# Kernel tuning notes

Hardware: AMD Instinct MI355X
Metric: run time of the kernel (lower is better)

## Reference

```python
"""Hybrid decoder trunk: DEPTH layers with parallel head groups (Hymba-style).

Each layer: RMSNorm -> ONE combined input projection whose columns are split into
  [diff-attention q | k | v | RG-LRU x-branch | RG-LRU gate-branch]
  head group A: causal differential attention (4 heads, partial rotary on first 1/4 of head dims)
  head group B: Griffin recurrent block (width-4 causal depthwise conv -> RG-LRU scan, times GeLU gate)
  group outputs concatenated -> ONE output projection -> residual add.
Then RMSNorm -> squared-ReLU MLP -> residual add, then a Gemma-3n style per-layer
input embedding: sigmoid(gate(RMSNorm(h))) * (p[l] @ W) added to the residual.
Final RMSNorm.

Inputs: x (BATCH, SEQ, D_MODEL) f32, p (DEPTH, BATCH, SEQ, 256) f32,
positions (BATCH, SEQ) int32, stacked per-layer weights with leading DEPTH axis.
Output: (BATCH, SEQ, D_MODEL).
"""
import math
import jax, jax.numpy as jnp
from jax import lax

D_MODEL = 1024
BATCH = 16
SEQ = 2048
DEPTH = 4

ATTN_WIDTH = D_MODEL // 2
RNN_WIDTH = D_MODEL - ATTN_WIDTH
DIFF_HEAD_DIM = 64
N_DIFF_HEADS = ATTN_WIDTH // (2 * DIFF_HEAD_DIM)
V_HEAD_DIM = 2 * DIFF_HEAD_DIM
ROT_DIM = DIFF_HEAD_DIM // 4
ROPE_THETA = 500000.0
LRU_BLOCK = 64
N_LRU_BLOCKS = RNN_WIDTH // LRU_BLOCK
CONV_WIDTH = 4
LRU_C = 8.0
D_FF = 4 * D_MODEL
PLE_DIM = 256
Q_BLOCK = 128
EPS = 1e-6
IN_WIDTH = 3 * ATTN_WIDTH + 2 * RNN_WIDTH


def rms_norm(x, g):
    xf = x.astype(jnp.float32)
    y = xf * lax.rsqrt(jnp.mean(xf * xf, axis=-1, keepdims=True) + EPS)
    return (y * g.astype(jnp.float32)).astype(x.dtype)


def partial_rope(x, positions):
    half = ROT_DIM // 2
    inv_freq = ROPE_THETA ** (-jnp.arange(half, dtype=jnp.float32) * 2.0 / ROT_DIM)
    ang = positions.astype(jnp.float32)[..., None] * inv_freq
    cos = jnp.cos(ang)[:, :, None, None, :]
    sin = jnp.sin(ang)[:, :, None, None, :]
    xr = x[..., :ROT_DIM].astype(jnp.float32)
    x1, x2 = xr[..., :half], xr[..., half:]
    rot = jnp.concatenate([x1 * cos - x2 * sin, x2 * cos + x1 * sin], axis=-1)
    return jnp.concatenate([rot.astype(x.dtype), x[..., ROT_DIM:]], axis=-1)


def diff_attention(q, k, v, lam):
    B, S = q.shape[0], q.shape[1]
    nb = S // Q_BLOCK
    scale = DIFF_HEAD_DIM ** -0.5
    qb = q.reshape(B, nb, Q_BLOCK, N_DIFF_HEADS, 2, DIFF_HEAD_DIM).transpose(1, 0, 2, 3, 4, 5)
    q_idx = jnp.arange(S).reshape(nb, Q_BLOCK)
    k_idx = jnp.arange(S)

    def block(args):
        q_blk, qi = args
        s = jnp.einsum('bqhcd,bkhcd->bhcqk', q_blk, k).astype(jnp.float32) * scale
        mask = qi[:, None] >= k_idx[None, :]
        s = jnp.where(mask, s, -jnp.inf)
        pr = jax.nn.softmax(s, axis=-1)
        attn = pr[:, :, 0] - lam * pr[:, :, 1]
        return jnp.einsum('bhqk,bkhe->bqhe', attn.astype(v.dtype), v)

    out = lax.map(block, (qb, q_idx))
    return out.transpose(1, 0, 2, 3, 4).reshape(B, S, N_DIFF_HEADS, V_HEAD_DIM)


def causal_depthwise_conv(x, w, b):
    y = lax.conv_general_dilated(
        x, w[:, None, :].astype(x.dtype), window_strides=(1,),
        padding=[(CONV_WIDTH - 1, 0)],
        dimension_numbers=('NWC', 'WIO', 'NWC'),
        feature_group_count=x.shape[-1])
    return y + b


def rg_lru(x, w_a, b_a, w_x, b_x, lam_param):
    B, S, _ = x.shape
    xb = x.reshape(B, S, N_LRU_BLOCKS, LRU_BLOCK)
    r = jax.nn.sigmoid((jnp.einsum('bsgi,gij->bsgj', xb, w_a).reshape(B, S, RNN_WIDTH) + b_a).astype(jnp.float32))
    i = jax.nn.sigmoid((jnp.einsum('bsgi,gij->bsgj', xb, w_x).reshape(B, S, RNN_WIDTH) + b_x).astype(jnp.float32))
    log_a = -LRU_C * r * jax.nn.softplus(-lam_param.astype(jnp.float32))
    a = jnp.exp(log_a)
    b = jnp.sqrt(-jnp.expm1(2.0 * log_a)) * (i * x.astype(jnp.float32))

    def combine(left, right):
        a_l, b_l = left
        a_r, b_r = right
        return a_l * a_r, a_r * b_l + b_r

    _, h = lax.associative_scan(combine, (a, b), axis=1)
    return h.astype(x.dtype)


def setup_inputs(seed: int = 0) -> dict:
    key = jax.random.key(seed)
    ks = jax.random.split(key, 24)
    f32 = jnp.float32
    nrm = lambda k, shape, s: jax.random.normal(k, shape, f32) * s
    gain = lambda k, shape: 1.0 + 0.05 * jax.random.normal(k, shape, f32)
    a0 = jax.random.uniform(ks[15], (DEPTH, RNN_WIDTH), f32, 0.9, 0.999)
    s0 = a0 ** (1.0 / LRU_C)
    lru_lambda = jnp.log(s0) - jnp.log1p(-s0)
    positions = jnp.broadcast_to(jnp.arange(SEQ, dtype=jnp.int32)[None, :], (BATCH, SEQ))
    return {
        'x': nrm(ks[0], (BATCH, SEQ, D_MODEL), 1.0),
        'p': nrm(ks[1], (DEPTH, BATCH, SEQ, PLE_DIM), 1.0),
        'positions': positions,
        'w_in': nrm(ks[2], (DEPTH, D_MODEL, IN_WIDTH), D_MODEL ** -0.5),
        'w_out': nrm(ks[3], (DEPTH, D_MODEL, D_MODEL), D_MODEL ** -0.5),
        'g_mix': gain(ks[4], (DEPTH, D_MODEL)),
        'g_subln': gain(ks[5], (DEPTH, V_HEAD_DIM)),
        'lam_q': nrm(ks[6], (DEPTH, 2, DIFF_HEAD_DIM), 0.1),
        'lam_k': nrm(ks[7], (DEPTH, 2, DIFF_HEAD_DIM), 0.1),
        'conv_w': nrm(ks[8], (DEPTH, CONV_WIDTH, RNN_WIDTH), CONV_WIDTH ** -0.5),
        'conv_b': nrm(ks[9], (DEPTH, RNN_WIDTH), 0.01),
        'w_gate_a': nrm(ks[10], (DEPTH, N_LRU_BLOCKS, LRU_BLOCK, LRU_BLOCK), LRU_BLOCK ** -0.5),
        'b_gate_a': nrm(ks[11], (DEPTH, RNN_WIDTH), 0.01),
        'w_gate_x': nrm(ks[12], (DEPTH, N_LRU_BLOCKS, LRU_BLOCK, LRU_BLOCK), LRU_BLOCK ** -0.5),
        'b_gate_x': nrm(ks[13], (DEPTH, RNN_WIDTH), 0.01),
        'lru_lambda': lru_lambda,
        'g_mlp': gain(ks[14], (DEPTH, D_MODEL)),
        'w_mlp_in': nrm(ks[16], (DEPTH, D_MODEL, D_FF), D_MODEL ** -0.5),
        'w_mlp_out': nrm(ks[17], (DEPTH, D_FF, D_MODEL), D_FF ** -0.5),
        'g_ple': gain(ks[18], (DEPTH, D_MODEL)),
        'w_ple_gate': nrm(ks[19], (DEPTH, D_MODEL, D_MODEL), D_MODEL ** -0.5),
        'w_ple_proj': nrm(ks[20], (DEPTH, PLE_DIM, D_MODEL), PLE_DIM ** -0.5),
        'g_final': gain(ks[21], (D_MODEL,)),
    }


def reference(x, p, positions, w_in, w_out, g_mix, g_subln, lam_q, lam_k, conv_w, conv_b,
              w_gate_a, b_gate_a, w_gate_x, b_gate_x, lru_lambda, g_mlp, w_mlp_in, w_mlp_out,
              g_ple, w_ple_gate, w_ple_proj, g_final):
    B, S, _ = x.shape
    h = x
    A, R = ATTN_WIDTH, RNN_WIDTH
    for l in range(DEPTH):
        hn = rms_norm(h, g_mix[l])
        proj = hn @ w_in[l]
        q, k, v, xr, gr = jnp.split(proj, [A, 2 * A, 3 * A, 3 * A + R], axis=-1)
        q = partial_rope(q.reshape(B, S, N_DIFF_HEADS, 2, DIFF_HEAD_DIM), positions)
        k = partial_rope(k.reshape(B, S, N_DIFF_HEADS, 2, DIFF_HEAD_DIM), positions)
        v = v.reshape(B, S, N_DIFF_HEADS, V_HEAD_DIM)
        lam_init = 0.8 - 0.6 * math.exp(-0.3 * l)
        dots = jnp.sum(lam_q[l].astype(jnp.float32) * lam_k[l].astype(jnp.float32), axis=-1)
        lam = jnp.exp(dots[0]) - jnp.exp(dots[1]) + lam_init
        o = diff_attention(q, k, v, lam)
        o = (rms_norm(o, g_subln[l]) * (1.0 - lam_init)).reshape(B, S, A)
        xc = causal_depthwise_conv(xr, conv_w[l], conv_b[l])
        y = rg_lru(xc, w_gate_a[l], b_gate_a[l], w_gate_x[l], b_gate_x[l], lru_lambda[l])
        y = y * jax.nn.gelu(gr)
        h = h + jnp.concatenate([o, y], axis=-1) @ w_out[l]
        hm = rms_norm(h, g_mlp[l])
        h = h + jnp.square(jax.nn.relu(hm @ w_mlp_in[l])) @ w_mlp_out[l]
        gate = jax.nn.sigmoid(rms_norm(h, g_ple[l]) @ w_ple_gate[l])
        h = h + gate * (p[l] @ w_ple_proj[l])
    return rms_norm(h, g_final)
```

## Files before the change

kernel.hip:

```cpp
#include <hip/hip_runtime.h>
#include <cstdio>
#include <cstdint>
__device__ __forceinline__ int tid_opaque() { int t = threadIdx.x; asm volatile("" : "+v"(t)); return t; }
namespace pg8 {
#define PG8_LAS __attribute__((address_space(3)))
typedef unsigned short bf16_t;
typedef short bf16x8 __attribute__((ext_vector_type(8)));
typedef float f32x4 __attribute__((ext_vector_type(4)));
typedef unsigned u32x4 __attribute__((ext_vector_type(4)));
constexpr int BM = 256, BK = 64, HALF = 128, HTB = HALF * BK * 2  , STAGE_BYTES = 8 * HTB, NXCD = 8, WGM = 8;

__host__ __device__ __forceinline__ int lds_byte(int r, int c) { const int st = (r >> 4) * 2 + (c >> 5), rr = r & 15, cc = c & 31, ob = rr * 64 + cc * 2; return st * 1024 + (ob ^ (((ob >> 9) & 1) << 5)); }
__host__ __device__ __forceinline__ void stage_rc(int b, int& R, int& C) { const int st = b / 1024, sb = b % 1024, swz = sb ^ (((sb >> 9) & 1) << 5); R = (st >> 1) * 16 + swz / 64; C = (st & 1) * 32 + (swz % 64) / 2; }
__host__ __device__ __forceinline__ int perm32(int rho) { const int n = rho >> 4, i = rho & 15; return 8 * (i >> 2) + 4 * n + (i & 3); }

struct Unit { int pm, pn; };
struct Gemm { const bf16_t* A; const bf16_t* Bt; int M, N, K; };

struct StaticOrder {
    int nM, nN, nwg, G, c;
    __host__ __device__ void init(int M, int N, int G_, int c_) { nM = M / BM; nN = N / BM; nwg = nM * nN; G = G_; c = c_; }
    __host__ __device__ bool next(int i, Unit& u) const {
        const long L = (long)i * G + c; if (L >= nwg) return false;
        int wgid = (int)L; { const int q = nwg / NXCD, r = nwg % NXCD, xcd = wgid % NXCD, off = wgid / NXCD; wgid = (xcd < r ? xcd * (q + 1) : r * (q + 1) + (xcd - r) * q) + off; }
// ... 715 lines not shown
#define RLX_AGENT __ATOMIC_RELAXED, __HIP_MEMORY_SCOPE_AGENT
#define XB_TMO      128
#define XB_XCNT(j)  (256  + 64 * (j))
#define XB_XSUB(j)  (1280 + 64 * (j))
#define XB_XGEN(j)  (2304 + 64 * (j))
#define XB_TOP      3328
#define XB_TOPGEN   3392
#define XCD_BAR_WORDS 3456
#define XB_SPIN_CAP (1u << 18)

__device__ __forceinline__ unsigned xb_ld(unsigned* p)              { return __hip_atomic_load(p, __ATOMIC_RELAXED, __HIP_MEMORY_SCOPE_AGENT); }
__device__ __forceinline__ unsigned xb_add(unsigned* p, unsigned v) { return __hip_atomic_fetch_add(p, v, __ATOMIC_RELAXED, __HIP_MEMORY_SCOPE_AGENT); }
__device__ __forceinline__ unsigned xb_xcc_id() { return (unsigned)__builtin_amdgcn_s_getreg((3 << 11) | 20) & 0xFu; }
#define XB_SPIN(cond, bar) do { unsigned _sp = 0; while (cond) { __builtin_amdgcn_s_sleep(1); \
    if ((++_sp & 255u) == 0u) { if (xb_ld(&(bar)[XB_TMO])) break; if (_sp > XB_SPIN_CAP) { atomicAdd(&(bar)[XB_TMO], 1u); break; } } } } while (0)

struct XcdBarrier {
    unsigned* bar; unsigned x;
    volatile LAS unsigned* st;
};

__device__ __forceinline__ XcdBarrier xcd_barrier_post(unsigned* bar, volatile LAS unsigned* st) {
    XcdBarrier b; b.bar = bar; b.x = xb_xcc_id(); b.st = st;
    if (threadIdx.x == 0) (void)xb_add(&bar[XB_XCNT(b.x)], 1u);
    return b;
}
__device__ __forceinline__ void xcd_barrier_complete(unsigned* bar, unsigned x, unsigned& nloc, unsigned& nx) {
    const unsigned G = gridDim.x * gridDim.y * gridDim.z;
    unsigned sum, cnt, mine, sp = 0u;
    for (;;) {
        sum = 0u; cnt = 0u; mine = 0u;
#pragma unroll
        for (unsigned j = 0; j < 16; ++j) { const unsigned c = xb_ld(&bar[XB_XCNT(j)]); sum += c; cnt += (c > 0u) ? 1u : 0u; mine = (j == x) ? c : mine; }
        if (sum == G) break;
        __builtin_amdgcn_s_sleep(1);
        if ((++sp & 255u) == 0u) { if (xb_ld(&bar[XB_TMO])) break; if (sp > XB_SPIN_CAP) { atomicAdd(&bar[XB_TMO], 1u); break; } }
    }
    nloc = mine > 0u ? mine : 1u; nx = cnt > 0u ? cnt : 1u;
}

__device__ __forceinline__ void xcd_barrier(const XcdBarrier& b) {
    asm volatile("s_waitcnt vmcnt(0)" ::: "memory");
    __syncthreads();
    if (threadIdx.x == 0) {
        unsigned* bar = b.bar;
        __builtin_amdgcn_s_waitcnt(0);
        unsigned nloc = b.st[0], nx = b.st[1];
        if (nloc == 0u) { xcd_barrier_complete(bar, b.x, nloc, nx); b.st[0] = nloc; b.st[1] = nx; }
        const unsigned old = xb_add(&bar[XB_XSUB(b.x)], 1u);
        const unsigned gen = old / nloc;
        if (old + 1u == (gen + 1u) * nloc) {
            __builtin_amdgcn_fence(__ATOMIC_RELEASE, "agent");
            asm volatile("s_waitcnt vmcnt(0)" ::: "memory");
            const unsigned og = xb_add(&bar[XB_TOP], 1u);
            const unsigned tg = og / nx;
            if (og + 1u == (tg + 1u) * nx) xb_add(&bar[XB_TOPGEN], 1u);
            else XB_SPIN(xb_ld(&bar[XB_TOPGEN]) == tg, bar);
            __builtin_amdgcn_fence(__ATOMIC_ACQUIRE, "agent");
            xb_add(&bar[XB_XGEN(b.x)], 1u);
            asm volatile("s_waitcnt vmcnt(0)" ::: "memory");
        } else {
            XB_SPIN(xb_ld(&bar[XB_XGEN(b.x)]) == gen, bar);
            __builtin_amdgcn_fence(__ATOMIC_ACQUIRE, "agent");
            asm volatile("s_waitcnt vmcnt(0)" ::: "memory");
        }
    }
    __syncthreads();
}

struct Frame {
    LAS unsigned char* lds;
    LAS const unsigned long long* tab;
};
struct Who { int tid, lane, wave, vcu, G; };
__device__ __forceinline__ Who who() { Who w; w.tid = tid_opaque(); w.lane = w.tid & 63; w.wave = __builtin_amdgcn_readfirstlane(w.tid >> 6);
    int bx = blockIdx.x, G = gridDim.x; asm volatile("" : "+s"(bx), "+s"(G)); w.G = G; w.vcu = (G % 8 == 0) ? (bx % 8) * (G / 8) + bx / 8 : bx; return w; }
__device__ __forceinline__ int opaque_s(int v) { asm volatile("" : "+s"(v)); return v; }
__device__ __forceinline__ const void* ptab(LAS const unsigned long long* tab, int k) {
    const unsigned long long v = tab[k]; const unsigned lo = __builtin_amdgcn_readfirstlane((unsigned)v), hi = __builtin_amdgcn_readfirstlane((unsigned)(v >> 32));
    GAS const char* g = (GAS const char*)(((unsigned long long)hi << 32) | lo);
    return (const void*)g;
}
#define FIN(k) ((const float*)ptab(F.tab, (k)))
#define FOUT() ((float*)ptab(F.tab, 23))
#define FWS(off) ((unsigned char*)ptab(F.tab, 24) + (off))
enum { I_X = 0, I_P, I_POS, I_WIN, I_WOUT, I_GMIX, I_GSUBLN, I_LAMQ, I_LAMK, I_CONVW, I_CONVB, I_WGA, I_BGA, I_WGX, I_BGX, I_LRULAM, I_GMLP, I_WMLPIN, I_WMLPOUT, I_GPLE, I_WPLEGATE, I_WPLEPROJ, I_GFINAL };

__device__ __forceinline__ float wave_sum(float v) {
#pragma unroll
    for (int o = 1; o < 64; o <<= 1) v += __shfl_xor(v, o);
    return v;
}
__device__ __forceinline__ void p0_transpose_item(const float* W, const float* gain, int K, int N, bf16* WT, LAS float* scr, int item, int lane) {
    const int nblk = N / 32, kb = item / nblk, nb = item % nblk, k0 = 64 * kb, n0 = 32 * nb;
    const int c = lane & 7;
    float v[32];
#pragma unroll
    for (int i = 0; i < 32; ++i) v[i] = W[(size_t)(k0 + 2 * i + (lane >> 5)) * N + n0 + (lane & 31)];
    f32x4 ga = {1.f, 1.f, 1.f, 1.f}, gb = ga;
    if (gain) { ga = *(const f32x4*)(gain + k0 + 8 * c); gb = *(const f32x4*)(gain + k0 + 8 * c + 4); }
#pragma unroll
    for (int i = 0; i < 32; ++i) scr[(2 * i + (lane >> 5)) * 33 + (lane & 31)] = v[i];
    LDS_WAIT(); asm volatile("" ::: "memory");
#pragma unroll
    for (int j = 0; j < 4; ++j) { const int n = (lane >> 3) + 8 * j; const LAS float* s = scr + (8 * c) * 33 + n;
        v4u o; o.x = pk2(s[0 * 33] * ga.x, s[1 * 33] * ga.y); o.y = pk2(s[2 * 33] * ga.z, s[3 * 33] * ga.w); o.z = pk2(s[4 * 33] * gb.x, s[5 * 33] * gb.y); o.w = pk2(s[6 * 33] * gb.z, s[7 * 33] * gb.w);
        *(GAS v4u*)(WT + (size_t)(n0 + n) * K + k0 + 8 * c) = o; }
    LDS_WAIT(); asm volatile("" ::: "memory");
}
// ... 6 lines not shown
    constexpr int I_IN = (D / 64) * (INW / 32), I_OUT = (D / 64) * (D / 32), I_1 = (D / 64) * (FF / 32), I_2 = (FF / 64) * (D / 32), I_PG = I_OUT, I_PP = (PLE / 64) * (D / 32);
    constexpr int PER_L = I_IN + I_OUT + I_1 + I_2 + I_PG + I_PP;
    for (int it = gw; it < DEPTH * PER_L; it += NGW) {
        const int l = it / PER_L; int r = it % PER_L; bf16* wl = (bf16*)(ws + WS_W + (size_t)l * W_LAYER);
        if (r < I_IN) { p0_transpose_item(w_in + (size_t)l * D * INW, g_mix + l * D, D, INW, (bf16*)((unsigned char*)wl + WO_IN), scr, r, W.lane); continue; } r -= I_IN;
        if (r < I_OUT) { p0_transpose_item(w_out + (size_t)l * D * D, nullptr, D, D, (bf16*)((unsigned char*)wl + WO_OUT), scr, r, W.lane); continue; } r -= I_OUT;
        if (r < I_1) { p0_transpose_item(w_mlp_in + (size_t)l * D * FF, g_mlp + l * D, D, FF, (bf16*)((unsigned char*)wl + WO_W1), scr, r, W.lane); continue; } r -= I_1;
        if (r < I_2) { p0_transpose_item(w_mlp_out + (size_t)l * FF * D, nullptr, FF, D, (bf16*)((unsigned char*)wl + WO_W2), scr, r, W.lane); continue; } r -= I_2;
        if (r < I_PG) { p0_transpose_item(w_ple_gate + (size_t)l * D * D, g_ple + l * D, D, D, (bf16*)((unsigned char*)wl + WO_PG), scr, r, W.lane); continue; } r -= I_PG;
        p0_transpose_item(w_ple_proj + (size_t)l * PLE * D, nullptr, PLE, D, (bf16*)((unsigned char*)wl + WO_PP), scr, r, W.lane);
    }
    const float* x_ = FIN(I_X); bf16* XB1_ = (bf16*)FOUT(); float* SSQ1_ = (float*)(ws + WS_SSQ1); float* CS_ = (float*)(ws + WS_CS); const int* pos_ = (const int*)FIN(I_POS);
#pragma unroll 4
    for (int m = gw; m < M; m += NGW) {
        const GAS f32x4* xr = (const GAS f32x4*)(x_ + (size_t)m * D) + W.lane;
        GAS unsigned long long* o8 = (GAS unsigned long long*)(XB1_ + (size_t)m * D) + W.lane; float s = 0.f;
#pragma unroll
        for (int j = 0; j < 4; ++j) { const f32x4 v = xr[64 * j]; s += (v.x * v.x + v.y * v.y) + (v.z * v.z + v.w * v.w);
            o8[64 * j] = (unsigned long long)pk2(v.x, v.y) | ((unsigned long long)pk2(v.z, v.w) << 32); }
        s = wave_sum(s);
        if (W.lane < 16) SSQ1_[(size_t)m * 16 + W.lane] = (W.lane == 0) ? s : 0.f;
    }
}
__device__ __forceinline__ void convert_p(Frame& F, int l) {
    const Who W = who();
    const float* src = FIN(I_P) + (size_t)l * M * PLE; bf16* P16_ = (bf16*)FWS(WS_P16);
#pragma unroll 4
    for (size_t e = (size_t)W.vcu * NWAVES * 64 + W.tid; e < (size_t)M * PLE / 8; e += (size_t)W.G * NWAVES * 64) {
        const f32x4 a = *(const GAS f32x4*)(src + e * 8), b = *(const GAS f32x4*)(src + e * 8 + 4);
        v4u o; o.x = pk2(a.x, a.y); o.y = pk2(a.z, a.w); o.z = pk2(b.x, b.y); o.w = pk2(b.z, b.w);
        *(GAS v4u*)(P16_ + e * 8) = o; }
}
__device__ __forceinline__ void final_norm(Frame& F) {
    const Who W = who();
    const int gw = W.vcu * NWAVES + W.wave, NGW = W.G * NWAVES;
    const float* SSQ1_ = (const float*)FWS(WS_SSQ1); float* O_ = FOUT(); const float* gf_ = FIN(I_GFINAL); const bf16* XBF_ = (const bf16*)FWS(WS_XBF);
#pragma unroll 4
    for (int m = gw; m < M; m += NGW) {
        const float rs = pg8::row_rs(SSQ1_, m);
        const GAS unsigned long long* hr = (const GAS unsigned long long*)(XBF_ + (size_t)m * D) + W.lane; GAS f32x4* orow = (GAS f32x4*)(O_ + (size_t)m * D) + W.lane; const GAS f32x4* gr = (const GAS f32x4*)gf_ + W.lane;
#pragma unroll
        for (int j = 0; j < 4; ++j) { const unsigned long long w8 = hr[64 * j]; const unsigned lo = (unsigned)w8, hi = (unsigned)(w8 >> 32); const f32x4 g = gr[64 * j];
            const f32x4 v = {pg8::bf_lo(lo), pg8::bf_hi(lo), pg8::bf_lo(hi), pg8::bf_hi(hi)}; orow[64 * j] = v * rs * g; }
    }
}

__device__ __forceinline__ void lru_item(Frame& F, int l, int item) {
    const int b = item >> 4, g = (item >> 1) & 7, hf = item & 1;
    const int tid_ = tid_opaque(), lane = tid_ & 63, w = __builtin_amdgcn_readfirstlane(tid_ >> 6), r = lane & 15, q = lane >> 4;
    LAS float* xcs = (LAS float*)(F.lds + w * 4352);
    LAS float* car = (LAS float*)(F.lds + 36864);
    const bf16* pj = (const bf16*)FWS(WS_PROJ) + (size_t)b * SEQ * INW;
    bf16* ao = (bf16*)FWS(WS_AO) + (size_t)b * SEQ * D;
    v4u* lb = (v4u*)FWS(WS_XB0) + ((size_t)item * NWAVES + w) * (16 * 2 * 64) + lane;
    const int t0 = w * 256;
    const bf16* gcol = pj + 3 * AW + RW + g * 64 + hf * 32 + r;
    bf16* ycol = ao + AW + g * 64 + hf * 32 + r;
    float hin[2] = {0.f, 0.f};
    {
        const int cch = g * 64 + lane;
        const float* conv_w = FIN(I_CONVW);
        const float cw0 = conv_w[(l * 4 + 0) * RW + cch], cw1 = conv_w[(l * 4 + 1) * RW + cch], cw2 = conv_w[(l * 4 + 2) * RW + cch], cw3 = conv_w[(l * 4 + 3) * RW + cch], cb = FIN(I_CONVB)[l * RW + cch];
        bf16x8 Bf[2][2][2];
#pragma unroll
        for (int gate = 0; gate < 2; ++gate) { const float* W = (gate ? FIN(I_WGX) : FIN(I_WGA)) + (size_t)(l * 8 + g) * 64 * 64;
#pragma unroll
            for (int n = 0; n < 2; ++n)
#pragma unroll
                for (int kk = 0; kk < 2; ++kk) { const float* wp = W + (size_t)(32 * kk + 8 * q) * 64 + hf * 32 + 16 * n + r; v4u pw;
                    pw.x = pk2(wp[0 * 64], wp[1 * 64]); pw.y = pk2(wp[2 * 64], wp[3 * 64]); pw.z = pk2(wp[4 * 64], wp[5 * 64]); pw.w = pk2(wp[6 * 64], wp[7 * 64]);
                    Bf[gate][n][kk] = __builtin_bit_cast(bf16x8, pw); } }
        float ba[2], bx[2], sp8[2];
#pragma unroll
        for (int n = 0; n < 2; ++n) { const int ch = l * RW + g * 64 + hf * 32 + 16 * n + r; ba[n] = FIN(I_BGA)[ch]; bx[n] = FIN(I_BGX)[ch];
            const float z = -FIN(I_LRULAM)[ch]; sp8[n] = 8.f * (fmaxf(z, 0.f) + log1pf(__expf(-fabsf(z)))); }
        const bf16* xcol = pj + 3 * AW + cch;
// ... 10 lines not shown
#pragma unroll
            for (int tt = 0; tt < 16; ++tt) xn[tt] = xcol[(size_t)(tn + tt) * INW];
#pragma unroll
            for (int tt = 0; tt < 16; ++tt) { const float xv = bf2f(xq[tt]); const float xc = cb + cw0 * h3 + cw1 * h2 + cw2 * h1 + cw3 * xv; h3 = h2; h2 = h1; h1 = xv; xcs[tt * 68 + lane] = xc; }
            asm volatile("s_waitcnt lgkmcnt(0)" ::: "memory");
            bf16x8 Af[2];
#pragma unroll
            for (int kk = 0; kk < 2; ++kk) { const LAS f32x4* ap = (const LAS f32x4*)(xcs + r * 68 + 32 * kk + 8 * q); const f32x4 a0 = ap[0], a1 = ap[1];
                v4u pw; pw.x = pk2(a0.x, a0.y); pw.y = pk2(a0.z, a0.w); pw.z = pk2(a1.x, a1.y); pw.w = pk2(a1.z, a1.w); Af[kk] = __builtin_bit_cast(bf16x8, pw); }
            f32x4 Da[2], Dx[2];
#pragma unroll
            for (int n = 0; n < 2; ++n) { Da[n] = (f32x4){0.f, 0.f, 0.f, 0.f}; Dx[n] = Da[n];
#pragma unroll
                for (int kk = 0; kk < 2; ++kk) { Da[n] = __builtin_amdgcn_mfma_f32_16x16x32_bf16(Af[kk], Bf[0][n][kk], Da[n], 0, 0, 0); Dx[n] = __builtin_amdgcn_mfma_f32_16x16x32_bf16(Af[kk], Bf[1][n][kk], Dx[n], 0, 0, 0); } }
#pragma unroll
            for (int n = 0; n < 2; ++n) {
                float a[4], bb[4]; v4u st;
#pragma unroll
                for (int i = 0; i < 4; ++i) { const float xcv = xcs[(4 * q + i) * 68 + hf * 32 + 16 * n + r];
                    const float ra = sigmoid_f(Da[n][i] + ba[n]), ix = sigmoid_f(Dx[n][i] + bx[n]);
                    const float la = -ra * sp8[n];
                    const float y2 = 2.f * la;
                    const float ser = -y2 * (1.f + y2 * (0.5f + y2 * (0.16666667f + y2 * (0.041666668f + y2 * 0.008333334f))));
                    const float a2 = __builtin_amdgcn_exp2f(1.4426950408889634f * y2);
                    const float em = (y2 > -0.25f) ? ser : (1.f - a2);
                    const float bv = __builtin_amdgcn_sqrtf(fmaxf(em, 0.f)) * (ix * xcv);
                    const unsigned pr = pk2(la * 1.4426950408889634f, bv); st[i] = pr;
                    a[i] = __builtin_amdgcn_exp2f(bf2f((unsigned short)(pr & 0xffffu))); bb[i] = __uint_as_float(pr & 0xffff0000u); }
                lb[(sc * 2 + n) * 64] = st;
                const float Al = (a[0] * a[1]) * (a[2] * a[3]);
                const float Hl = ((bb[0] * a[1] + bb[1]) * a[2] + bb[2]) * a[3] + bb[3];
                const float A0 = __shfl(Al, r), A1 = __shfl(Al, r + 16), A2 = __shfl(Al, r + 32), A3 = __shfl(Al, r + 48);
                const float H0 = __shfl(Hl, r), H1 = __shfl(Hl, r + 16), H2 = __shfl(Hl, r + 32), H3 = __shfl(Hl, r + 48);
                const float c0 = hrun[n], c1 = A0 * c0 + H0, c2 = A1 * c1 + H1, c3 = A2 * c2 + H2, c4 = A3 * c3 + H3;
                hrun[n] = c4; Arun[n] *= (A0 * A1) * (A2 * A3);
            }
#pragma unroll
            for (int tt = 0; tt < 16; ++tt) xq[tt] = xn[tt];
        }
        if (q == 0) {
#pragma unroll
            for (int n = 0; n < 2; ++n) { car[w * 64 + n * 16 + r] = Arun[n]; car[w * 64 + 32 + n * 16 + r] = hrun[n]; } }
        __syncthreads();
#pragma unroll
        for (int n = 0; n < 2; ++n) { float h = 0.f; for (int w2 = 0; w2 < w; ++w2) h = car[w2 * 64 + n * 16 + r] * h + car[w2 * 64 + 32 + n * 16 + r]; hin[n] = h; }
    }
    {
        VM_WAIT();
// ... 13 lines not shown
                float a[4], bb[4];
#pragma unroll
                for (int i = 0; i < 4; ++i) { const unsigned pr = cur[n][i]; a[i] = __builtin_amdgcn_exp2f(__uint_as_float(pr << 16)); bb[i] = __uint_as_float(pr & 0xffff0000u); }
                const float Al = (a[0] * a[1]) * (a[2] * a[3]);
                const float Hl = ((bb[0] * a[1] + bb[1]) * a[2] + bb[2]) * a[3] + bb[3];
                const float A0 = __shfl(Al, r), A1 = __shfl(Al, r + 16), A2 = __shfl(Al, r + 32);
                const float H0 = __shfl(Hl, r), H1 = __shfl(Hl, r + 16), H2 = __shfl(Hl, r + 32), H3 = __shfl(Hl, r + 48), A3 = __shfl(Al, r + 48);
                const float c0 = hrun[n], c1 = A0 * c0 + H0, c2 = A1 * c1 + H1, c3 = A2 * c2 + H2, c4 = A3 * c3 + H3;
                hrun[n] = c4;
                float h = (q == 0) ? c0 : (q == 1) ? c1 : (q == 2) ? c2 : c3;
#pragma unroll
                for (int i = 0; i < 4; ++i) { h = a[i] * h + bb[i]; const float gv = bf2f(gq[n][i]);
                    const float ge = gv * sigmoid_f(1.5957691216057308f * (gv + 0.044715f * gv * gv * gv));
                    ycol[(size_t)(ts + 4 * q + i) * D + 16 * n] = (bf16)(pk2(h * ge, 0.f) & 0xffffu); }
            }
            cur[0] = nxt[0]; cur[1] = nxt[1];
        }
    }
    __syncthreads();
}

__device__ __forceinline__ void attn_post(Frame& F, int l, int b, int h, int qb, float lam, float oscale) {
    const int tid_ = tid_opaque(), lane = tid_ & 63, wave_ = __builtin_amdgcn_readfirstlane(tid_ >> 6), rsub = lane >> 4, e8 = (lane & 15) * 8;
    const float* gs = FIN(I_GSUBLN) + l * 128 + e8; const bf16* OV_ = (const bf16*)FWS(WS_OV); bf16* AO_ = (bf16*)FWS(WS_AO); const f32x4 g0 = *(const f32x4*)gs, g1 = *(const f32x4*)(gs + 4);
    const size_t rowbase = (size_t)b * SEQ + qb * 256 + wave_ * 32;
#pragma unroll 4
    for (int it = 0; it < 8; ++it) { const size_t row = rowbase + it * 4 + rsub;
        const v4u a = *(const GAS v4u*)(OV_ + row * D + h * 256 + e8), c = *(const GAS v4u*)(OV_ + row * D + h * 256 + 128 + e8);
        f32x4 d0 = {pg8::bf_lo(a.x) - lam * pg8::bf_lo(c.x), pg8::bf_hi(a.x) - lam * pg8::bf_hi(c.x), pg8::bf_lo(a.y) - lam * pg8::bf_lo(c.y), pg8::bf_hi(a.y) - lam * pg8::bf_hi(c.y)};
        f32x4 d1 = {pg8::bf_lo(a.z) - lam * pg8::bf_lo(c.z), pg8::bf_hi(a.z) - lam * pg8::bf_hi(c.z), pg8::bf_lo(a.w) - lam * pg8::bf_lo(c.w), pg8::bf_hi(a.w) - lam * pg8::bf_hi(c.w)};
        float ss = pg8::sumsq8(d0, d1);
        ss += __shfl_xor(ss, 1); ss += __shfl_xor(ss, 2); ss += __shfl_xor(ss, 4); ss += __shfl_xor(ss, 8);
        const float rs = __builtin_amdgcn_rsqf(ss * (1.f / 128.f) + 1e-6f) * oscale;
        d0 = d0 * rs * g0; d1 = d1 * rs * g1;
        v4u o; o.x = pk2(d0.x, d0.y); o.y = pk2(d0.z, d0.w); o.z = pk2(d1.x, d1.y); o.w = pk2(d1.z, d1.w);
        *(GAS v4u*)(AO_ + row * D + h * 128 + e8) = o; }
}

struct Args { const void* in[23]; float* out; unsigned char* ws; int ph_lo, ph_hi; };
constexpr int N_PHASES = 2 + 6 * DEPTH;
__global__ void __launch_bounds__(NWAVES * 64, 2) hymba_fwd(Args args) {
    extern __shared__ __attribute__((aligned(16))) unsigned char lds[];
    cg::grid_group grid = cg::this_grid();
    Frame F;
    F.lds = (LAS unsigned char*)lds;
    { LAS unsigned long long* tabw = (LAS unsigned long long*)(F.lds + RING_BYTES + 1024);
      if (threadIdx.x == 0) {
#pragma unroll
          for (int k = 0; k < 23; ++k) tabw[k] = (unsigned long long)args.in[k];
          tabw[23] = (unsigned long long)args.out; tabw[24] = (unsigned long long)args.ws; }
      F.tab = tabw; }
    __syncthreads();
    const int lo = args.ph_lo, hi = args.ph_hi;
#define IN(k) (lo <= (k) && (k) < hi)
#define SEAM(k) do { if (IN(k) && IN((k) + 1)) xcd_barrier(bar); } while (0)

    if (blockIdx.x == 0) { unsigned* bw = (unsigned*)args.ws; for (int u = threadIdx.x; u < XCD_BAR_WORDS; u += NWAVES * 64) bw[u] = 0u; }
    if (threadIdx.x < 2) ((volatile LAS unsigned*)(F.lds + RING_BYTES + 2048))[threadIdx.x] = 0u;
    if (IN(0)) { p0_prologue(F); }
    grid.sync();
    XcdBarrier bar = xcd_barrier_post((unsigned*)args.ws, (volatile LAS unsigned*)(F.lds + RING_BYTES + 2048));

#pragma unroll 1
    for (int l_ = 0; l_ < DEPTH; ++l_) {
        const int pb = 1 + 6 * l_;
        if (IN(pb + 0)) {
            const Who W = who(); const int l = opaque_s(l_);
            unsigned char* ws = FWS(0); const unsigned char* wl = ws + WS_W + (size_t)l * W_LAYER;
            pg8::Gemm g{(const bf16*)FOUT(), (const bf16*)(wl + WO_IN), M, INW, D}; pg8::StaticOrder S; S.init(M, INW, W.G, opaque_s((int)blockIdx.x));
            pg8::EpiIn E{(bf16*)(ws + WS_PROJ), INW, (const float*)(ws + WS_SSQ1), (const int*)FIN(I_POS), attn_body::C2};
            pg8::gemm_phase<pg8::EpiIn, pg8::StaticOrder, true, true>(F.lds, g, S, E);
        }
        SEAM(pb + 0);
        if (IN(pb + 1)) {
            const Who W = who(); const int l = opaque_s(l_);
            float lam, oscale;
            { const float* lq = FIN(I_LAMQ) + l * 128; const float* lk = FIN(I_LAMK) + l * 128;
              const float d0 = wave_sum(lq[W.lane] * lk[W.lane]), d1 = wave_sum(lq[64 + W.lane] * lk[64 + W.lane]);
              const float li = 0.8f - 0.6f * __expf(-0.3f * (float)l); lam = __expf(d0) - __expf(d1) + li; oscale = 1.f - li; }
#if defined(PROBE_ATTN2)
            for (int rep_ = 0; rep_ < 2; ++rep_)
#endif
            for (int item = W.vcu; item < 256; item += W.G) {
                const int bh = item >> 2, s = item & 3, b = bh >> 2, h = bh & 3;
                const attn_body::bf16* pj = (const attn_body::bf16*)((const bf16*)FWS(WS_PROJ) + (size_t)b * SEQ * INW); attn_body::bf16* ov = (attn_body::bf16*)((bf16*)FWS(WS_OV) + (size_t)b * SEQ * D);
#pragma unroll 1
                for (int k = 0; k < 2; ++k) { const int qb = k ? 7 - s : s;
#pragma unroll 1
                    for (int c = 0; c < 2; ++c)
                        attn2::attn_unit128<8>(qb, pj + (h * 2 + c) * 64, pj + AW + (h * 2 + c) * 64, pj + 2 * AW + h * 128, ov + h * 256 + c * 128, (char*)lds);
                    VM_WAIT(); __syncthreads(); __builtin_amdgcn_fence(__ATOMIC_ACQUIRE, "agent"); VM_WAIT();
                    attn_post(F, l, b, h, qb, lam, oscale);
                }
            }
            __syncthreads();
#if defined(PROBE_LRU2)
            for (int rep_ = 0; rep_ < 2; ++rep_)
#endif
            for (int item = W.vcu; item < 256; item += W.G) lru_item(F, l, item);
        }
        SEAM(pb + 1);
        if (IN(pb + 2)) {
            const Who W = who(); const int l = opaque_s(l_);
            unsigned char* ws = FWS(0); const unsigned char* wl = ws + WS_W + (size_t)l * W_LAYER;
            pg8::Gemm g{(const bf16*)(ws + WS_AO), (const bf16*)(wl + WO_OUT), M, D, D}; pg8::StaticOrder S; S.init(M, D, W.G, opaque_s((int)blockIdx.x));
            pg8::EpiRes E{(const bf16*)FOUT(), (bf16*)(ws + WS_XB0), (float*)(ws + WS_SSQ0)};
            pg8::gemm_phase<pg8::EpiRes, pg8::StaticOrder, true, true>(F.lds, g, S, E);
        }
        SEAM(pb + 2);
        if (IN(pb + 3)) {
            const Who W = who(); const int l = opaque_s(l_);
            convert_p(F, l);
            unsigned char* ws = FWS(0); const unsigned char* wl = ws + WS_W + (size_t)l * W_LAYER;
            pg8::Gemm g{(const bf16*)(ws + WS_XB0), (const bf16*)(wl + WO_W1), M, FF, D}; pg8::StaticOrder S; S.init(M, FF, W.G, opaque_s((int)blockIdx.x));
            pg8::EpiMlpIn E{(bf16*)(ws + WS_HB), FF, (const float*)(ws + WS_SSQ0)};
            pg8::gemm_phase<pg8::EpiMlpIn, pg8::StaticOrder, true, true>(F.lds, g, S, E);
        }
        SEAM(pb + 3);
        if (IN(pb + 4)) {
            const Who W = who(); const int l = opaque_s(l_);
            unsigned char* ws = FWS(0); const unsigned char* wl = ws + WS_W + (size_t)l * W_LAYER;
            pg8::Gemm g{(const bf16*)(ws + WS_HB), (const bf16*)(wl + WO_W2), M, D, FF}; pg8::StaticOrder S; S.init(M, D, W.G, opaque_s((int)blockIdx.x));
            pg8::EpiRes E{(const bf16*)(ws + WS_XB0), (bf16*)(ws + WS_XB0), (float*)(ws + WS_SSQ0)};
            pg8::gemm_phase<pg8::EpiRes, pg8::StaticOrder, true, true>(F.lds, g, S, E);
        }
        SEAM(pb + 4);
        if (IN(pb + 5)) {
            const Who W = who(); const int l = opaque_s(l_);
            { unsigned char* ws = FWS(0); const unsigned char* wl = ws + WS_W + (size_t)l * W_LAYER;
              pg8::Gemm g{(const bf16*)(ws + WS_P16), (const bf16*)(wl + WO_PP), M, D, opaque_s(PLE)}; pg8::StaticOrder S; S.init(M, D, W.G, opaque_s((int)blockIdx.x));
              pg8::EpiPlain E{(bf16*)(ws + WS_PP), D};
              pg8::gemm_phase<pg8::EpiPlain, pg8::StaticOrder, true, true>(F.lds, g, S, E); }
            VM_WAIT(); __syncthreads();
            { unsigned char* ws = FWS(0); const unsigned char* wl = ws + WS_W + (size_t)l * W_LAYER;
              pg8::Gemm g{(const bf16*)(ws + WS_XB0), (const bf16*)(wl + WO_PG), M, D, D}; pg8::StaticOrder S; S.init(M, D, W.G, opaque_s((int)blockIdx.x));
              pg8::EpiPle E{(const bf16*)(ws + WS_XB0), (l == DEPTH - 1) ? (bf16*)(ws + WS_XBF) : (bf16*)FOUT(), (const float*)(ws + WS_SSQ0), (float*)(ws + WS_SSQ1), (const bf16*)(ws + WS_PP)};
              pg8::gemm_phase<pg8::EpiPle, pg8::StaticOrder, true, true>(F.lds, g, S, E); }
        }
        SEAM(pb + 5);
    }
    if (IN(N_PHASES - 1)) final_norm(F);
#undef IN
#undef SEAM
}

extern "C" void kernel_launch(void* const* d_in, const int* in_sizes, int n_in, void* d_out, int out_size, void* d_ws, size_t ws_size, hipStream_t stream) {
    static int grid = 0;
    if (grid == 0) {
        if (n_in != 23 || in_sizes[0] != M * D || out_size != M * D || ws_size < WS_END) { fprintf(stderr, "kernel_launch: unexpected shapes: n_in %d in0 %d out %d ws %zu (need %zu); nothing launched\n", n_in, n_in > 0 ? in_sizes[0] : -1, out_size, ws_size, (size_t)WS_END); grid = -1; return; }
        int dev = 0, cus = 0, per_cu = 0;
        if (hipGetDevice(&dev) != hipSuccess || hipDeviceGetAttribute(&cus, hipDeviceAttributeMultiprocessorCount, dev) != hipSuccess) { grid = -1; return; }
        if (hipFuncSetAttribute((const void*)hymba_fwd, hipFuncAttributeMaxDynamicSharedMemorySize, LDS_BYTES) != hipSuccess) { fprintf(stderr, "kernel_launch: hipFuncSetAttribute failed\n"); grid = -1; return; }
        if (hipOccupancyMaxActiveBlocksPerMultiprocessor(&per_cu, (const void*)hymba_fwd, NWAVES * 64, LDS_BYTES) != hipSuccess || per_cu < 1) { fprintf(stderr, "kernel_launch: occupancy query reports %d\n", per_cu); per_cu = 1; }
        (void)hipGetLastError();
        grid = cus * per_cu;
    }
    if (grid < 0) return;
    Args a{};
    for (int i = 0; i < 23; ++i) a.in[i] = d_in[i];
    a.out = (float*)d_out; a.ws = (unsigned char*)d_ws;
#ifndef MK_CUTS
    a.ph_lo = 0; a.ph_hi = N_PHASES;
    void* kargs[] = {&a};
    hipError_t e = hipLaunchCooperativeKernel((const void*)hymba_fwd, dim3(grid), dim3(NWAVES * 64), kargs, LDS_BYTES, stream);
    if (e != hipSuccess) fprintf(stderr, "kernel_launch: cooperative launch failed: %s (grid %d)\n", hipGetErrorString(e), grid);
#else
// ... 6 lines not shown
```

Measured before the change: 4.996 ms.

## Add XCD-local barrier mode with per-XCD row buffers and background p conversion

Detects at runtime whether blocks are evenly spread over 8 XCDs and, if so, gives each block a logical id so every XCD owns a contiguous M/8 row slab. Intermediate buffers are remapped to per-XCD regions, and most phase seams use a cheaper XCD-local barrier instead of the device-wide two-level barrier. The p-to-bf16 conversion moves out of the MLP phase and is split into three slices run by non-leader waves while wave 0 waits in the barrier. It also tweaks the LRU decay math to reuse exp(la) squared and fully unrolls attn_post; the risks are correctness of the row-locality assumption across phases and extra workspace use.

```diff
diff --git a/kernel.hip b/kernel.hip
--- a/kernel.hip
+++ b/kernel.hip
@@ -761,7 +761,7 @@
 
 __device__ __forceinline__ XcdBarrier xcd_barrier_post(unsigned* bar, volatile LAS unsigned* st) {
     XcdBarrier b; b.bar = bar; b.x = xb_xcc_id(); b.st = st;
-    if (threadIdx.x == 0) (void)xb_add(&bar[XB_XCNT(b.x)], 1u);
+    if (threadIdx.x == 0) st[4] = xb_add(&bar[XB_XCNT(b.x)], 1u);
     return b;
 }
 __device__ __forceinline__ void xcd_barrier_complete(unsigned* bar, unsigned x, unsigned& nloc, unsigned& nx) {
@@ -806,14 +806,64 @@
     }
     __syncthreads();
 }
+template <class BG> __device__ __forceinline__ void xcd_barrier_bg(const XcdBarrier& b, const BG& bgwork) {
+    asm volatile("s_waitcnt vmcnt(0)" ::: "memory");
+    __syncthreads();
+    if (threadIdx.x == 0) {
+        unsigned* bar = b.bar;
+        __builtin_amdgcn_s_waitcnt(0);
+        unsigned nloc = b.st[0], nx = b.st[1];
+        if (nloc == 0u) { xcd_barrier_complete(bar, b.x, nloc, nx); b.st[0] = nloc; b.st[1] = nx; }
+        const unsigned old = xb_add(&bar[XB_XSUB(b.x)], 1u);
+        const unsigned gen = old / nloc;
+        if (old + 1u == (gen + 1u) * nloc) {
+            __builtin_amdgcn_fence(__ATOMIC_RELEASE, "agent");
+            asm volatile("s_waitcnt vmcnt(0)" ::: "memory");
+            const unsigned og = xb_add(&bar[XB_TOP], 1u);
+            const unsigned tg = og / nx;
+            if (og + 1u == (tg + 1u) * nx) xb_add(&bar[XB_TOPGEN], 1u);
+            else XB_SPIN(xb_ld(&bar[XB_TOPGEN]) == tg, bar);
+            __builtin_amdgcn_fence(__ATOMIC_ACQUIRE, "agent");
+            xb_add(&bar[XB_XGEN(b.x)], 1u);
+            asm volatile("s_waitcnt vmcnt(0)" ::: "memory");
+        } else {
+            XB_SPIN(xb_ld(&bar[XB_XGEN(b.x)]) == gen, bar);
+            __builtin_amdgcn_fence(__ATOMIC_ACQUIRE, "agent");
+            asm volatile("s_waitcnt vmcnt(0)" ::: "memory");
+        }
+    }
+    if (threadIdx.x >= 64) bgwork();
+    __syncthreads();
+}
+template <class BG> __device__ __forceinline__ void xcd_barrier_local_bg(const XcdBarrier& b, const BG& bgwork, bool with_bg) {
+    asm volatile("s_waitcnt vmcnt(0)" ::: "memory");
+    __syncthreads();
+    if (threadIdx.x == 0) {
+        unsigned* bar = b.bar;
+        __builtin_amdgcn_s_waitcnt(0);
+        const unsigned nloc = b.st[0];
+        const unsigned old = xb_add(&bar[XB_XSUB(b.x)], 1u);
+        const unsigned gen = old / nloc;
+        if (old + 1u == (gen + 1u) * nloc) xb_add(&bar[XB_XGEN(b.x)], 1u);
+        else XB_SPIN(xb_ld(&bar[XB_XGEN(b.x)]) == gen, bar);
+        __builtin_amdgcn_fence(__ATOMIC_ACQUIRE, "agent");
+        asm volatile("s_waitcnt vmcnt(0)" ::: "memory");
+    }
+    if (with_bg && threadIdx.x >= 64) bgwork();
+    __syncthreads();
+}
 
 struct Frame {
     LAS unsigned char* lds;
     LAS const unsigned long long* tab;
 };
-struct Who { int tid, lane, wave, vcu, G; };
+struct Who { int tid, lane, wave, vcu, G, bx, local; };
+constexpr int LDSW_OFF = 131072 + 2048;
 __device__ __forceinline__ Who who() { Who w; w.tid = tid_opaque(); w.lane = w.tid & 63; w.wave = __builtin_amdgcn_readfirstlane(w.tid >> 6);
-    int bx = blockIdx.x, G = gridDim.x; asm volatile("" : "+s"(bx), "+s"(G)); w.G = G; w.vcu = (G % 8 == 0) ? (bx % 8) * (G / 8) + bx / 8 : bx; return w; }
+    extern __shared__ __attribute__((aligned(16))) unsigned char lds_who_[];
+    volatile LAS unsigned* cw = (volatile LAS unsigned*)((LAS unsigned char*)lds_who_ + LDSW_OFF);
+    int bx = __builtin_amdgcn_readfirstlane((int)cw[2]), lc = __builtin_amdgcn_readfirstlane((int)cw[3]), G = gridDim.x; asm volatile("" : "+s"(bx), "+s"(G), "+s"(lc));
+    w.G = G; w.bx = bx; w.local = lc; w.vcu = (G % 8 == 0) ? (bx % 8) * (G / 8) + bx / 8 : bx; return w; }
 __device__ __forceinline__ int opaque_s(int v) { asm volatile("" : "+s"(v)); return v; }
 __device__ __forceinline__ const void* ptab(LAS const unsigned long long* tab, int k) {
     const unsigned long long v = tab[k]; const unsigned lo = __builtin_amdgcn_readfirstlane((unsigned)v), hi = __builtin_amdgcn_readfirstlane((unsigned)(v >> 32));
@@ -824,6 +874,14 @@
 #define FOUT() ((float*)ptab(F.tab, 23))
 #define FWS(off) ((unsigned char*)ptab(F.tab, 24) + (off))
 enum { I_X = 0, I_P, I_POS, I_WIN, I_WOUT, I_GMIX, I_GSUBLN, I_LAMQ, I_LAMK, I_CONVW, I_CONVB, I_WGA, I_BGA, I_WGX, I_BGX, I_LRULAM, I_GMLP, I_WMLPIN, I_WMLPOUT, I_GPLE, I_WPLEGATE, I_WPLEPROJ, I_GFINAL };
+enum { RB_PROJ, RB_OV, RB_AO, RB_HB, RB_PP, RB_XBF };
+#define RBUF(which) ((bf16*)rbuf_(FWS(0), W.local, W.bx, (which)))
+__device__ __forceinline__ unsigned char* rbuf_(unsigned char* ws, int local, int bx, int which) {
+    const size_t pitchB = (which == RB_PROJ) ? (size_t)INW * 2 : (which == RB_HB) ? (size_t)FF * 2 : (size_t)D * 2;
+    if (!local) return ws + (which == RB_PROJ ? WS_PROJ : which == RB_OV ? WS_OV : which == RB_AO ? WS_AO : which == RB_HB ? WS_HB : which == RB_PP ? WS_PP : WS_XBF);
+    const size_t x = (size_t)(bx % 8), off = (which == RB_OV) ? 20 * MiB : (which == RB_AO) ? 28 * MiB : (which == RB_XBF) ? 8 * MiB : 0;
+    return ws + WS_R + x * (36 * MiB) + off - x * (size_t)(M / 8) * pitchB;
+}
 
 __device__ __forceinline__ float wave_sum(float v) {
 #pragma unroll
@@ -876,21 +934,25 @@
         if (W.lane < 16) SSQ1_[(size_t)m * 16 + W.lane] = (W.lane == 0) ? s : 0.f;
     }
 }
-__device__ __forceinline__ void convert_p(Frame& F, int l) {
+__device__ __forceinline__ void convert_p_slice(Frame& F, int l, int slice) {
     const Who W = who();
     const float* src = FIN(I_P) + (size_t)l * M * PLE; bf16* P16_ = (bf16*)FWS(WS_P16);
+    const size_t NV = W.local ? (size_t)(M / 8) * PLE / 8 : (size_t)M * PLE / 8, base = W.local ? (size_t)(W.bx % 8) * NV : 0;
+    const size_t PER = (NV + 2) / 3, lo = (size_t)slice * PER, hi = (lo + PER < NV) ? lo + PER : NV;
+    const size_t nthr = (W.local ? (size_t)(W.G / 8) : (size_t)W.G) * (NWAVES - 1) * 64, me = (W.local ? (size_t)(W.bx / 8) : (size_t)W.bx) * (NWAVES - 1) * 64 + (W.tid - 64);
 #pragma unroll 4
-    for (size_t e = (size_t)W.vcu * NWAVES * 64 + W.tid; e < (size_t)M * PLE / 8; e += (size_t)W.G * NWAVES * 64) {
-        const f32x4 a = *(const GAS f32x4*)(src + e * 8), b = *(const GAS f32x4*)(src + e * 8 + 4);
+    for (size_t e = lo + me; e < hi; e += nthr) {
+        const f32x4 a = *(const GAS f32x4*)(src + (base + e) * 8), b = *(const GAS f32x4*)(src + (base + e) * 8 + 4);
         v4u o; o.x = pk2(a.x, a.y); o.y = pk2(a.z, a.w); o.z = pk2(b.x, b.y); o.w = pk2(b.z, b.w);
-        *(GAS v4u*)(P16_ + e * 8) = o; }
-}
+        *(GAS v4u*)(P16_ + (base + e) * 8) = o; }
+}
+struct BgConvert { Frame F; int l, slice; __device__ __forceinline__ void operator()() const { Frame f = F; convert_p_slice(f, l, slice); } };
 __device__ __forceinline__ void final_norm(Frame& F) {
     const Who W = who();
-    const int gw = W.vcu * NWAVES + W.wave, NGW = W.G * NWAVES;
-    const float* SSQ1_ = (const float*)FWS(WS_SSQ1); float* O_ = FOUT(); const float* gf_ = FIN(I_GFINAL); const bf16* XBF_ = (const bf16*)FWS(WS_XBF);
+    const int NGW = (W.local ? W.G / 8 : W.G) * NWAVES, gw = (W.local ? W.bx / 8 : W.bx) * NWAVES + W.wave, m0 = W.local ? (W.bx % 8) * (M / 8) : 0, m1 = W.local ? m0 + M / 8 : M;
+    const float* SSQ1_ = (const float*)FWS(WS_SSQ1); float* O_ = FOUT(); const float* gf_ = FIN(I_GFINAL); const bf16* XBF_ = RBUF(RB_XBF);
 #pragma unroll 4
-    for (int m = gw; m < M; m += NGW) {
+    for (int m = m0 + gw; m < m1; m += NGW) {
         const float rs = pg8::row_rs(SSQ1_, m);
         const GAS unsigned long long* hr = (const GAS unsigned long long*)(XBF_ + (size_t)m * D) + W.lane; GAS f32x4* orow = (GAS f32x4*)(O_ + (size_t)m * D) + W.lane; const GAS f32x4* gr = (const GAS f32x4*)gf_ + W.lane;
 #pragma unroll
@@ -904,8 +966,9 @@
     const int tid_ = tid_opaque(), lane = tid_ & 63, w = __builtin_amdgcn_readfirstlane(tid_ >> 6), r = lane & 15, q = lane >> 4;
     LAS float* xcs = (LAS float*)(F.lds + w * 4352);
     LAS float* car = (LAS float*)(F.lds + 36864);
-    const bf16* pj = (const bf16*)FWS(WS_PROJ) + (size_t)b * SEQ * INW;
-    bf16* ao = (bf16*)FWS(WS_AO) + (size_t)b * SEQ * D;
+    const Who W = who();
+    const bf16* pj = RBUF(RB_PROJ) + (size_t)b * SEQ * INW;
+    bf16* ao = RBUF(RB_AO) + (size_t)b * SEQ * D;
     v4u* lb = (v4u*)FWS(WS_XB0) + ((size_t)item * NWAVES + w) * (16 * 2 * 64) + lane;
     const int t0 = w * 256;
     const bf16* gcol = pj + 3 * AW + RW + g * 64 + hf * 32 + r;
@@ -962,8 +1025,8 @@
                     const float la = -ra * sp8[n];
                     const float y2 = 2.f * la;
                     const float ser = -y2 * (1.f + y2 * (0.5f + y2 * (0.16666667f + y2 * (0.041666668f + y2 * 0.008333334f))));
-                    const float a2 = __builtin_amdgcn_exp2f(1.4426950408889634f * y2);
-                    const float em = (y2 > -0.25f) ? ser : (1.f - a2);
+                    const float av = __builtin_amdgcn_exp2f(1.4426950408889634f * la);
+                    const float em = (y2 > -0.25f) ? ser : (1.f - av * av);
                     const float bv = __builtin_amdgcn_sqrtf(fmaxf(em, 0.f)) * (ix * xcv);
                     const unsigned pr = pk2(la * 1.4426950408889634f, bv); st[i] = pr;
                     a[i] = __builtin_amdgcn_exp2f(bf2f((unsigned short)(pr & 0xffffu))); bb[i] = __uint_as_float(pr & 0xffff0000u); }
@@ -1023,9 +1086,9 @@
 
 __device__ __forceinline__ void attn_post(Frame& F, int l, int b, int h, int qb, float lam, float oscale) {
     const int tid_ = tid_opaque(), lane = tid_ & 63, wave_ = __builtin_amdgcn_readfirstlane(tid_ >> 6), rsub = lane >> 4, e8 = (lane & 15) * 8;
-    const float* gs = FIN(I_GSUBLN) + l * 128 + e8; const bf16* OV_ = (const bf16*)FWS(WS_OV); bf16* AO_ = (bf16*)FWS(WS_AO); const f32x4 g0 = *(const f32x4*)gs, g1 = *(const f32x4*)(gs + 4);
+    const float* gs = FIN(I_GSUBLN) + l * 128 + e8; const Who W = who(); const bf16* OV_ = RBUF(RB_OV); bf16* AO_ = RBUF(RB_AO); const f32x4 g0 = *(const f32x4*)gs, g1 = *(const f32x4*)(gs + 4);
     const size_t rowbase = (size_t)b * SEQ + qb * 256 + wave_ * 32;
-#pragma unroll 4
+#pragma unroll
     for (int it = 0; it < 8; ++it) { const size_t row = rowbase + it * 4 + rsub;
         const v4u a = *(const GAS v4u*)(OV_ + row * D + h * 256 + e8), c = *(const GAS v4u*)(OV_ + row * D + h * 256 + 128 + e8);
         f32x4 d0 = {pg8::bf_lo(a.x) - lam * pg8::bf_lo(c.x), pg8::bf_hi(a.x) - lam * pg8::bf_hi(c.x), pg8::bf_lo(a.y) - lam * pg8::bf_lo(c.y), pg8::bf_hi(a.y) - lam * pg8::bf_hi(c.y)};
@@ -1054,13 +1117,25 @@
     __syncthreads();
     const int lo = args.ph_lo, hi = args.ph_hi;
 #define IN(k) (lo <= (k) && (k) < hi)
-#define SEAM(k) do { if (IN(k) && IN((k) + 1)) xcd_barrier(bar); } while (0)
+#define SEAM(k) do { if (IN(k) && IN((k) + 1)) { if (local_mode && (k) != N_PHASES - 2) {     const BgConvert bg{F, 0, 0}; xcd_barrier_local_bg(bar, bg, false); } else xcd_barrier(bar); } } while (0)
+#define SEAM_BG(k, sl) do { const BgConvert bg{F, opaque_s(l_), (sl)}; if (IN(k) && IN((k) + 1)) { if (local_mode) xcd_barrier_local_bg(bar, bg, true); else xcd_barrier_bg(bar, bg); } else if (IN((k) + 1)) { if (threadIdx.x >= 64) bg(); __syncthreads(); } } while (0)
 
     if (blockIdx.x == 0) { unsigned* bw = (unsigned*)args.ws; for (int u = threadIdx.x; u < XCD_BAR_WORDS; u += NWAVES * 64) bw[u] = 0u; }
-    if (threadIdx.x < 2) ((volatile LAS unsigned*)(F.lds + RING_BYTES + 2048))[threadIdx.x] = 0u;
+    if (threadIdx.x < 8) ((volatile LAS unsigned*)(F.lds + LDSW_OFF))[threadIdx.x] = (threadIdx.x == 2) ? blockIdx.x : 0u;
+    __syncthreads();
     if (IN(0)) { p0_prologue(F); }
     grid.sync();
-    XcdBarrier bar = xcd_barrier_post((unsigned*)args.ws, (volatile LAS unsigned*)(F.lds + RING_BYTES + 2048));
+    XcdBarrier bar = xcd_barrier_post((unsigned*)args.ws, (volatile LAS unsigned*)(F.lds + LDSW_OFF));
+    xcd_barrier(bar);
+    if (threadIdx.x == 0) {
+        volatile LAS unsigned* cw = (volatile LAS unsigned*)(F.lds + LDSW_OFF); const unsigned G = gridDim.x, nloc = cw[0], nx = cw[1], rank = cw[4];
+        unsigned slot = 0u; bool uniform = true;
+#pragma unroll
+        for (unsigned j = 0; j < 16; ++j) { const unsigned c = xb_ld(&bar.bar[XB_XCNT(j)]); if (c > 0u) { if (j < bar.x) ++slot; if (c != nloc) uniform = false; } }
+        const bool local = uniform && nx == 8u && nloc * 8u == G && slot < 8u && rank < nloc && xb_ld(&bar.bar[XB_TMO]) == 0u;
+        cw[2] = local ? rank * 8u + slot : blockIdx.x; cw[3] = local ? 1u : 0u; }
+    __syncthreads();
+    const bool local_mode = __builtin_amdgcn_readfirstlane((int)((volatile LAS unsigned*)(F.lds + LDSW_OFF))[3]) != 0;
 
 #pragma unroll 1
     for (int l_ = 0; l_ < DEPTH; ++l_) {
@@ -1068,11 +1143,11 @@
         if (IN(pb + 0)) {
             const Who W = who(); const int l = opaque_s(l_);
             unsigned char* ws = FWS(0); const unsigned char* wl = ws + WS_W + (size_t)l * W_LAYER;
-            pg8::Gemm g{(const bf16*)FOUT(), (const bf16*)(wl + WO_IN), M, INW, D}; pg8::StaticOrder S; S.init(M, INW, W.G, opaque_s((int)blockIdx.x));
-            pg8::EpiIn E{(bf16*)(ws + WS_PROJ), INW, (const float*)(ws + WS_SSQ1), (const int*)FIN(I_POS), attn_body::C2};
+            pg8::Gemm g{(const bf16*)FOUT(), (const bf16*)(wl + WO_IN), M, INW, D}; pg8::StaticOrder S; S.init(M, INW, W.G, W.bx);
+            pg8::EpiIn E{RBUF(RB_PROJ), INW, (const float*)(ws + WS_SSQ1), (const int*)FIN(I_POS), attn_body::C2};
             pg8::gemm_phase<pg8::EpiIn, pg8::StaticOrder, true, true>(F.lds, g, S, E);
         }
-        SEAM(pb + 0);
+        SEAM_BG(pb + 0, 0);
         if (IN(pb + 1)) {
             const Who W = who(); const int l = opaque_s(l_);
             float lam, oscale;
@@ -1084,7 +1159,7 @@
 #endif
             for (int item = W.vcu; item < 256; item += W.G) {
                 const int bh = item >> 2, s = item & 3, b = bh >> 2, h = bh & 3;
-                const attn_body::bf16* pj = (const attn_body::bf16*)((const bf16*)FWS(WS_PROJ) + (size_t)b * SEQ * INW); attn_body::bf16* ov = (attn_body::bf16*)((bf16*)FWS(WS_OV) + (size_t)b * SEQ * D);
+                const attn_body::bf16* pj = (const attn_body::bf16*)(RBUF(RB_PROJ) + (size_t)b * SEQ * INW); attn_body::bf16* ov = (attn_body::bf16*)(RBUF(RB_OV) + (size_t)b * SEQ * D);
 #pragma unroll 1
                 for (int k = 0; k < 2; ++k) { const int qb = k ? 7 - s : s;
 #pragma unroll 1
@@ -1100,28 +1175,27 @@
 #endif
             for (int item = W.vcu; item < 256; item += W.G) lru_item(F, l, item);
         }
-        SEAM(pb + 1);
+        SEAM_BG(pb + 1, 1);
         if (IN(pb + 2)) {
             const Who W = who(); const int l = opaque_s(l_);
             unsigned char* ws = FWS(0); const unsigned char* wl = ws + WS_W + (size_t)l * W_LAYER;
-            pg8::Gemm g{(const bf16*)(ws + WS_AO), (const bf16*)(wl + WO_OUT), M, D, D}; pg8::StaticOrder S; S.init(M, D, W.G, opaque_s((int)blockIdx.x));
+            pg8::Gemm g{RBUF(RB_AO), (const bf16*)(wl + WO_OUT), M, D, D}; pg8::StaticOrder S; S.init(M, D, W.G, W.bx);
             pg8::EpiRes E{(const bf16*)FOUT(), (bf16*)(ws + WS_XB0), (float*)(ws + WS_SSQ0)};
             pg8::gemm_phase<pg8::EpiRes, pg8::StaticOrder, true, true>(F.lds, g, S, E);
         }
-        SEAM(pb + 2);
+        SEAM_BG(pb + 2, 2);
         if (IN(pb + 3)) {
             const Who W = who(); const int l = opaque_s(l_);
-            convert_p(F, l);
             unsigned char* ws = FWS(0); const unsigned char* wl = ws + WS_W + (size_t)l * W_LAYER;
-            pg8::Gemm g{(const bf16*)(ws + WS_XB0), (const bf16*)(wl + WO_W1), M, FF, D}; pg8::StaticOrder S; S.init(M, FF, W.G, opaque_s((int)blockIdx.x));
-            pg8::EpiMlpIn E{(bf16*)(ws + WS_HB), FF, (const float*)(ws + WS_SSQ0)};
+            pg8::Gemm g{(const bf16*)(ws + WS_XB0), (const bf16*)(wl + WO_W1), M, FF, D}; pg8::StaticOrder S; S.init(M, FF, W.G, W.bx);
+            pg8::EpiMlpIn E{RBUF(RB_HB), FF, (const float*)(ws + WS_SSQ0)};
             pg8::gemm_phase<pg8::EpiMlpIn, pg8::StaticOrder, true, true>(F.lds, g, S, E);
         }
         SEAM(pb + 3);
         if (IN(pb + 4)) {
             const Who W = who(); const int l = opaque_s(l_);
             unsigned char* ws = FWS(0); const unsigned char* wl = ws + WS_W + (size_t)l * W_LAYER;
-            pg8::Gemm g{(const bf16*)(ws + WS_HB), (const bf16*)(wl + WO_W2), M, D, FF}; pg8::StaticOrder S; S.init(M, D, W.G, opaque_s((int)blockIdx.x));
+            pg8::Gemm g{RBUF(RB_HB), (const bf16*)(wl + WO_W2), M, D, FF}; pg8::StaticOrder S; S.init(M, D, W.G, W.bx);
             pg8::EpiRes E{(const bf16*)(ws + WS_XB0), (bf16*)(ws + WS_XB0), (float*)(ws + WS_SSQ0)};
             pg8::gemm_phase<pg8::EpiRes, pg8::StaticOrder, true, true>(F.lds, g, S, E);
         }
@@ -1129,13 +1203,13 @@
         if (IN(pb + 5)) {
             const Who W = who(); const int l = opaque_s(l_);
             { unsigned char* ws = FWS(0); const unsigned char* wl = ws + WS_W + (size_t)l * W_LAYER;
-              pg8::Gemm g{(const bf16*)(ws + WS_P16), (const bf16*)(wl + WO_PP), M, D, opaque_s(PLE)}; pg8::StaticOrder S; S.init(M, D, W.G, opaque_s((int)blockIdx.x));
-              pg8::EpiPlain E{(bf16*)(ws + WS_PP), D};
+              pg8::Gemm g{(const bf16*)(ws + WS_P16), (const bf16*)(wl + WO_PP), M, D, opaque_s(PLE)}; pg8::StaticOrder S; S.init(M, D, W.G, W.bx);
+              pg8::EpiPlain E{RBUF(RB_PP), D};
               pg8::gemm_phase<pg8::EpiPlain, pg8::StaticOrder, true, true>(F.lds, g, S, E); }
             VM_WAIT(); __syncthreads();
             { unsigned char* ws = FWS(0); const unsigned char* wl = ws + WS_W + (size_t)l * W_LAYER;
-              pg8::Gemm g{(const bf16*)(ws + WS_XB0), (const bf16*)(wl + WO_PG), M, D, D}; pg8::StaticOrder S; S.init(M, D, W.G, opaque_s((int)blockIdx.x));
-              pg8::EpiPle E{(const bf16*)(ws + WS_XB0), (l == DEPTH - 1) ? (bf16*)(ws + WS_XBF) : (bf16*)FOUT(), (const float*)(ws + WS_SSQ0), (float*)(ws + WS_SSQ1), (const bf16*)(ws + WS_PP)};
+              pg8::Gemm g{(const bf16*)(ws + WS_XB0), (const bf16*)(wl + WO_PG), M, D, D}; pg8::StaticOrder S; S.init(M, D, W.G, W.bx);
+              pg8::EpiPle E{(const bf16*)(ws + WS_XB0), (l == DEPTH - 1) ? RBUF(RB_XBF) : (bf16*)FOUT(), (const float*)(ws + WS_SSQ0), (float*)(ws + WS_SSQ1), (const bf16*)RBUF(RB_PP)};
               pg8::gemm_phase<pg8::EpiPle, pg8::StaticOrder, true, true>(F.lds, g, S, E); }
         }
         SEAM(pb + 5);
@@ -1143,6 +1217,7 @@
     if (IN(N_PHASES - 1)) final_norm(F);
 #undef IN
 #undef SEAM
+#undef SEAM_BG
 }
 
 extern "C" void kernel_launch(void* const* d_in, const int* in_sizes, int n_in, void* d_out, int out_size, void* d_ws, size_t ws_size, hipStream_t stream) {
```

After: 4.933 ms. No clear change (-1.3%).
